# Optimization experiments

Hardware: AMD Instinct MI355X
Metric: run time of the kernel (lower is better)

Reference implementation:

```python
import math
import jax, jax.numpy as jnp
from jax import lax

D_MODEL = 1024
BATCH = 8
SEQ = 8192
DEPTH = 2
DEC_BATCH = 32
DEC_SEQ = 2048

HEAD_DIM = 64
A_Q_HEADS = 8
A_KV_HEADS = 2
A_GROUP = A_Q_HEADS // A_KV_HEADS
WINDOW = 128
BLOCK = 128
B_HEADS = 4
ATTN_HEADS = A_Q_HEADS + B_HEADS
NUM_BUCKETS = 32
MAX_DISTANCE = 128
C_WIDTH = 512
D_WIDTH = 512
SHORT_CONV = 3
CONF_CONV = 31
FFN_HIDDEN = ((8 * D_MODEL // 3 + 255) // 256) * 256
EPS = 1e-6

A_Q_W = A_Q_HEADS * HEAD_DIM
A_KV_W = A_KV_HEADS * HEAD_DIM
B_QK_W = B_HEADS * 2 * HEAD_DIM
B_V_W = B_HEADS * 2 * HEAD_DIM
ATTN_IN = A_Q_W + 2 * A_KV_W + 2 * B_QK_W + B_V_W
ATTN_OUT = A_Q_W + B_V_W
ATTN_SPLITS = [A_Q_W, A_Q_W + A_KV_W, A_Q_W + 2 * A_KV_W,
               A_Q_W + 2 * A_KV_W + B_QK_W, A_Q_W + 2 * A_KV_W + 2 * B_QK_W]
CONV_IN = 3 * C_WIDTH + 2 * D_WIDTH
CONV_OUT = C_WIDTH + D_WIDTH
N_EVEN = (DEPTH + 1) // 2
N_ODD = DEPTH // 2


def rms_norm(x, g):
    xf = x.astype(jnp.float32)
    y = xf * lax.rsqrt(jnp.mean(xf * xf, axis=-1, keepdims=True) + EPS) * g.astype(jnp.float32)
    return y.astype(x.dtype)


def layer_norm(x, g, b):
    xf = x.astype(jnp.float32)
    mu = jnp.mean(xf, axis=-1, keepdims=True)
    xc = xf - mu
    var = jnp.mean(xc * xc, axis=-1, keepdims=True)
    y = xc * lax.rsqrt(var + EPS) * g.astype(jnp.float32) + b.astype(jnp.float32)
    return y.astype(x.dtype)


def rel_bucket(rel):
    half = NUM_BUCKETS // 2
    max_exact = half // 2
    n = jnp.abs(rel)
    large = max_exact + (jnp.log(jnp.maximum(n, 1).astype(jnp.float32) / max_exact)
                         / math.log(MAX_DISTANCE / max_exact) * (half - max_exact)).astype(jnp.int32)
    large = jnp.minimum(large, half - 1)
    return jnp.where(rel > 0, half, 0) + jnp.where(n < max_exact, n, large)


def depthwise_conv(x, w):
    width, ch = w.shape
    return lax.conv_general_dilated(
        x, w[:, None, :].astype(x.dtype), window_strides=(1,),
        padding=[(width // 2, width // 2)],
        dimension_numbers=('NWC', 'WIO', 'NWC'), feature_group_count=ch)


def windowed_gqa(q, k, v, bias_table, sink):
    bsz, s_len = q.shape[0], q.shape[1]
    nb = s_len // BLOCK
    qb = q.reshape(bsz, nb, BLOCK, A_KV_HEADS, A_GROUP, HEAD_DIM)

    def band(t):
        tp = jnp.pad(t, ((0, 0), (BLOCK, BLOCK), (0, 0), (0, 0)))
        tp = tp.reshape(bsz, nb + 2, BLOCK, A_KV_HEADS, HEAD_DIM)
        return jnp.concatenate([tp[:, :-2], tp[:, 1:-1], tp[:, 2:]], axis=2)

    kb, vb = band(k), band(v)
    rel = (jnp.arange(3 * BLOCK)[None, :] - BLOCK) - jnp.arange(BLOCK)[:, None]
    bias = bias_table[rel_bucket(rel)].astype(jnp.float32)
    bias = bias.transpose(2, 0, 1).reshape(A_KV_HEADS, A_GROUP, BLOCK, 3 * BLOCK)
    key_pos = jnp.arange(nb)[:, None] * BLOCK - BLOCK + jnp.arange(3 * BLOCK)[None, :]
    valid = (key_pos >= 0) & (key_pos < s_len)
    mask = (jnp.abs(rel) <= WINDOW)[None, :, :] & valid[:, None, :]
    s = jnp.einsum('bnqhgd,bnkhd->bnhgqk', qb, kb).astype(jnp.float32) * (HEAD_DIM ** -0.5) + bias
    s = jnp.where(mask[None, :, None, None], s, -1e30)
    sk = sink.astype(jnp.float32).reshape(A_KV_HEADS, A_GROUP)[None, None, :, :, None, None]
    m = jnp.maximum(jnp.max(s, axis=-1, keepdims=True), sk)
    e = jnp.exp(s - m)
    p = e / (jnp.sum(e, axis=-1, keepdims=True) + jnp.exp(sk - m))
    o = jnp.einsum('bnhgqk,bnkhd->bnqhgd', p.astype(v.dtype), vb)
    return o.reshape(bsz, s_len, A_Q_HEADS * HEAD_DIM)


def differential_attention(q, k, v, bias_table, lam, subln_g, layer):
    bsz, s_len = q.shape[0], q.shape[1]
    nb = s_len // BLOCK
    lam_init = 0.8 - 0.6 * math.exp(-0.3 * layer)
    lf = lam.astype(jnp.float32)
    lam_full = jnp.exp(jnp.sum(lf[0] * lf[1])) - jnp.exp(jnp.sum(lf[2] * lf[3])) + lam_init
    k_pos = jnp.arange(s_len)
    qblocks = q.reshape(bsz, nb, BLOCK, B_HEADS, 2, HEAD_DIM).transpose(1, 0, 2, 3, 4, 5)

    def block(args):
        qblk, n = args
        q_pos = n * BLOCK + jnp.arange(BLOCK)
        bias = bias_table[rel_bucket(k_pos[None, :] - q_pos[:, None])].astype(jnp.float32)
        bias = bias.transpose(2, 0, 1)[None, :, None]
        s = jnp.einsum('bqhcd,bkhcd->bhcqk', qblk, k).astype(jnp.float32) * (HEAD_DIM ** -0.5) + bias
        p = jax.nn.softmax(s, axis=-1)
        p = p[:, :, 0] - lam_full * p[:, :, 1]
        return jnp.einsum('bhqk,bkhe->bqhe', p.astype(v.dtype), v)

    o = lax.map(block, (qblocks, jnp.arange(nb)))
    o = o.transpose(1, 0, 2, 3, 4).reshape(bsz, s_len, B_HEADS, 2 * HEAD_DIM)
    o = rms_norm(o, subln_g) * (1.0 - lam_init)
    return o.reshape(bsz, s_len, B_HEADS * 2 * HEAD_DIM)


def attention_mixer(h, w_in, w_out, a_qn, a_kn, a_sink, b_qn, b_kn, b_lam, b_subln, rel_bias, layer):
    bsz, s_len, _ = h.shape
    proj = h @ w_in
    qa, ka, va, qb, kb, vb = jnp.split(proj, ATTN_SPLITS, axis=-1)
    qa = rms_norm(qa.reshape(bsz, s_len, A_Q_HEADS, HEAD_DIM), a_qn)
    ka = rms_norm(ka.reshape(bsz, s_len, A_KV_HEADS, HEAD_DIM), a_kn)
    va = va.reshape(bsz, s_len, A_KV_HEADS, HEAD_DIM)
    ya = windowed_gqa(qa, ka, va, rel_bias[:, :A_Q_HEADS], a_sink)
    qb = rms_norm(qb.reshape(bsz, s_len, B_HEADS, 2, HEAD_DIM), b_qn)
    kb = rms_norm(kb.reshape(bsz, s_len, B_HEADS, 2, HEAD_DIM), b_kn)
    vb = vb.reshape(bsz, s_len, B_HEADS, 2 * HEAD_DIM)
    yb = differential_attention(qb, kb, vb, rel_bias[:, A_Q_HEADS:], b_lam, b_subln, layer)
    return jnp.concatenate([ya, yb], axis=-1) @ w_out


def conv_mixer(h, w_in, w_out, sc_w, dw_w, dw_b, ln_g, ln_b):
    proj = h @ w_in
    gb, gc, xc, conf = jnp.split(proj, [C_WIDTH, 2 * C_WIDTH, 3 * C_WIDTH], axis=-1)
    yc = gb * depthwise_conv(gc * xc, sc_w)
    a, gate = jnp.split(conf, 2, axis=-1)
    u = a * jax.nn.sigmoid(gate)
    u = depthwise_conv(u, dw_w) + dw_b
    u = jax.nn.silu(layer_norm(u, ln_g, ln_b))
    return jnp.concatenate([yc, u], axis=-1) @ w_out


def swiglu(h, w_gate, w_up, w_down):
    return (jax.nn.silu(h @ w_gate) * (h @ w_up)) @ w_down


def encoder_trunk(x, rel_bias, mix_norm, ffn_norm, w_gate, w_up, w_down,
                  attn_w_in, attn_w_out, a_q_norm, a_k_norm, a_sink,
                  b_q_norm, b_k_norm, b_lambda, b_subln,
                  conv_w_in, conv_w_out, short_conv_w, conf_dw_w, conf_dw_b, conf_ln_g, conf_ln_b):
    for l in range(DEPTH):
        i = l // 2
        h = rms_norm(x, mix_norm[l])
        if l % 2 == 0:
            mix = attention_mixer(h, attn_w_in[i], attn_w_out[i], a_q_norm[i], a_k_norm[i], a_sink[i],
                                  b_q_norm[i], b_k_norm[i], b_lambda[i], b_subln[i], rel_bias, l)
        else:
            mix = conv_mixer(h, conv_w_in[i], conv_w_out[i], short_conv_w[i], conf_dw_w[i],
                             conf_dw_b[i], conf_ln_g[i], conf_ln_b[i])
        x = x + mix
        x = x + swiglu(rms_norm(x, ffn_norm[l]), w_gate[l], w_up[l], w_down[l])
    return x


def setup_inputs(seed: int = 0) -> dict:
    key = jax.random.key(seed)
    ks = jax.random.split(key, 24)
    f32 = jnp.float32
    nrm = lambda k, shape, scale: jax.random.normal(k, shape, f32) * scale
    gain = lambda k, shape: 1.0 + 0.05 * jax.random.normal(k, shape, f32)
    return {
        "x_prompt": nrm(ks[0], (BATCH, SEQ, D_MODEL), 1.0),
        "x_sample": nrm(ks[1], (DEC_BATCH, DEC_SEQ, D_MODEL), 1.0),
        "rel_bias": nrm(ks[2], (NUM_BUCKETS, ATTN_HEADS), 0.5),
        "mix_norm": gain(ks[3], (DEPTH, D_MODEL)),
        "ffn_norm": gain(ks[4], (DEPTH, D_MODEL)),
        "w_gate": nrm(ks[5], (DEPTH, D_MODEL, FFN_HIDDEN), D_MODEL ** -0.5),
        "w_up": nrm(ks[6], (DEPTH, D_MODEL, FFN_HIDDEN), D_MODEL ** -0.5),
        "w_down": nrm(ks[7], (DEPTH, FFN_HIDDEN, D_MODEL), FFN_HIDDEN ** -0.5),
        "attn_w_in": nrm(ks[8], (N_EVEN, D_MODEL, ATTN_IN), D_MODEL ** -0.5),
        "attn_w_out": nrm(ks[9], (N_EVEN, ATTN_OUT, D_MODEL), ATTN_OUT ** -0.5),
        "a_q_norm": gain(ks[10], (N_EVEN, HEAD_DIM)),
        "a_k_norm": gain(ks[11], (N_EVEN, HEAD_DIM)),
        "a_sink": nrm(ks[12], (N_EVEN, A_Q_HEADS), 0.5),
        "b_q_norm": gain(ks[13], (N_EVEN, HEAD_DIM)),
        "b_k_norm": gain(ks[14], (N_EVEN, HEAD_DIM)),
        "b_lambda": nrm(ks[15], (N_EVEN, 4, HEAD_DIM), 0.1),
        "b_subln": gain(ks[16], (N_EVEN, 2 * HEAD_DIM)),
        "conv_w_in": nrm(ks[17], (N_ODD, D_MODEL, CONV_IN), D_MODEL ** -0.5),
        "conv_w_out": nrm(ks[18], (N_ODD, CONV_OUT, D_MODEL), CONV_OUT ** -0.5),
        "short_conv_w": nrm(ks[19], (N_ODD, SHORT_CONV, C_WIDTH), SHORT_CONV ** -0.5),
        "conf_dw_w": nrm(ks[20], (N_ODD, CONF_CONV, D_WIDTH), CONF_CONV ** -0.5),
        "conf_dw_b": nrm(ks[21], (N_ODD, D_WIDTH), 0.02),
        "conf_ln_g": gain(ks[22], (N_ODD, D_WIDTH)),
        "conf_ln_b": nrm(ks[23], (N_ODD, D_WIDTH), 0.02),
    }


def reference(x_prompt, x_sample, rel_bias, mix_norm, ffn_norm, w_gate, w_up, w_down,
              attn_w_in, attn_w_out, a_q_norm, a_k_norm, a_sink,
              b_q_norm, b_k_norm, b_lambda, b_subln,
              conv_w_in, conv_w_out, short_conv_w, conf_dw_w, conf_dw_b, conf_ln_g, conf_ln_b):
    y_prompt = encoder_trunk(x_prompt, rel_bias, mix_norm, ffn_norm, w_gate, w_up, w_down,
                             attn_w_in, attn_w_out, a_q_norm, a_k_norm, a_sink,
                             b_q_norm, b_k_norm, b_lambda, b_subln,
                             conv_w_in, conv_w_out, short_conv_w, conf_dw_w, conf_dw_b, conf_ln_g, conf_ln_b)
    y_sample = encoder_trunk(x_sample, rel_bias, mix_norm, ffn_norm, w_gate, w_up, w_down,
                             attn_w_in, attn_w_out, a_q_norm, a_k_norm, a_sink,
                             b_q_norm, b_k_norm, b_lambda, b_subln,
                             conv_w_in, conv_w_out, short_conv_w, conf_dw_w, conf_dw_b, conf_ln_g, conf_ln_b)
    return (y_prompt, y_sample)
```

## Files before the change

kernel.hip:

```cpp
#include <hip/hip_runtime.h>
#include <hip/hip_cooperative_groups.h>
#include <cstdio>
#include <cstdint>
namespace cg = cooperative_groups;
#ifndef PROBE_ATT
#define PROBE_ATT 1
#endif
#ifndef MK_N_LAUNCHES
#define MK_N_LAUNCHES 1
#endif
namespace pg8 {
#define PG8_LAS __attribute__((address_space(3)))
typedef unsigned short bf16_t;
typedef short bf16x8 __attribute__((ext_vector_type(8)));
typedef float f32x4 __attribute__((ext_vector_type(4)));
typedef unsigned u32x4 __attribute__((ext_vector_type(4)));
constexpr int BM = 256, BK = 64, HALF = 128, HTB = HALF * BK * 2  , STAGE_BYTES = 8 * HTB, NXCD = 8, WGM = 8;

__host__ __device__ __forceinline__ int lds_byte(int r, int c) { const int st = (r >> 4) * 2 + (c >> 5), rr = r & 15, cc = c & 31, ob = rr * 64 + cc * 2; return st * 1024 + (ob ^ (((ob >> 9) & 1) << 5)); }
__host__ __device__ __forceinline__ void stage_rc(int b, int& R, int& C) { const int st = b / 1024, sb = b % 1024, swz = sb ^ (((sb >> 9) & 1) << 5); R = (st >> 1) * 16 + swz / 64; C = (st & 1) * 32 + (swz % 64) / 2; }
__host__ __device__ __forceinline__ int perm32(int rho) { const int n = rho >> 4, i = rho & 15; return 8 * (i >> 2) + 4 * n + (i & 3); }

struct Unit { int pm, pn; };
struct Gemm { const bf16_t* A; const bf16_t* Bt; int M, N, K; };

struct StaticOrder {
    int nM, nN, nwg, G, c;
    __host__ __device__ void init(int M, int N, int G_, int c_) { nM = M / BM; nN = N / BM; nwg = nM * nN; G = G_; c = c_; }
    __host__ __device__ bool next(int i, Unit& u) const {
        const long L = (long)i * G + c; if (L >= nwg) return false;
        int wgid = (int)L; { const int q = nwg / NXCD, r = nwg % NXCD, xcd = wgid % NXCD, off = wgid / NXCD; wgid = (xcd < r ? xcd * (q + 1) : r * (q + 1) + (xcd - r) * q) + off; }
        const int nig = WGM * nN, gid = wgid / nig, fm = gid * WGM, gsz = (nM - fm) < WGM ? (nM - fm) : WGM;
        u.pm = fm + ((wgid % nig) % gsz); u.pn = (wgid % nig) / gsz; return true;
    }
    __device__ __forceinline__ void a_ready(const Unit&) const {}
    __device__ __forceinline__ void done(const Unit&) const {}
};

__device__ __forceinline__ unsigned cvt_pk_bf16(float lo, float hi) { unsigned r; asm volatile("v_cvt_pk_bf16_f32 %0, %1, %2" : "=v"(r) : "v"(lo), "v"(hi)); return r; }
typedef float f32x2 __attribute__((ext_vector_type(2)));
typedef unsigned u32x2 __attribute__((ext_vector_type(2)));
__device__ __forceinline__ float bf_lo(unsigned w) { return __uint_as_float(w << 16); }
__device__ __forceinline__ float bf_hi(unsigned w) { return __uint_as_float(w & 0xffff0000u); }
__device__ __forceinline__ float row_rstd(const float* ssq, int row) {
    const f32x4* p = (const f32x4*)(ssq + (size_t)row * 16);
    const f32x4 a = p[0], b = p[1], c = p[2], d = p[3];
    const float s = ((a[0] + a[1]) + (a[2] + a[3])) + ((b[0] + b[1]) + (b[2] + b[3])) + ((c[0] + c[1]) + (c[2] + c[3])) + ((d[0] + d[1]) + (d[2] + d[3]));
    return __builtin_amdgcn_rsqf(s * (1.0f / 1024.0f) + 1e-6f);
}
__device__ __forceinline__ float fast_sigmoid(float x) { return __builtin_amdgcn_rcpf(1.0f + __expf(-x)); }

constexpr int QKW = 1664;
constexpr int VT_PITCH = 131072 + 128;
constexpr float C2Q = 0.125f * 1.4426950408889634f;

struct EpiQKV {
    static constexpr bool PERM = true, AFTER_DRAIN = false;
    bf16_t* QK; bf16_t* VT; const float* ssq; const float* aq; const float* ak; const float* bq; const float* bk; PG8_LAS unsigned char* xlds;
    __device__ __forceinline__ void operator()(const f32x4 (&acc)[2][2][4][2], const Unit& u, int wr, int wc, int fr, int fq) const {
        const int L = u.pn * 256 + wc * 64;
        int kind; const float* gain = nullptr; float scale = 1.f; int ccol = 0, vrow = 0;
        if (L < 512) { kind = 0; gain = aq; scale = C2Q; ccol = L; }
        else if (L < 640) { kind = 0; gain = ak; ccol = L; }
        else if (L < 768) { kind = 1; vrow = L - 640; }
        else if (L < 1280) { kind = 0; gain = bq; scale = C2Q; ccol = L - 128; }
        else if (L < 1792) { kind = 0; gain = bk; ccol = L - 128; }
        else { kind = 1; vrow = L - 1792 + 128; }
        if (kind == 0) {
            f32x4 gv[2][2];
#pragma unroll
            for (int bj = 0; bj < 2; ++bj)
#pragma unroll
                for (int n = 0; n < 2; ++n) gv[bj][n] = *(const f32x4*)(gain + 32 * bj + 8 * fq + 4 * n);
#pragma unroll
            for (int ai = 0; ai < 2; ++ai)
#pragma unroll
                for (int m = 0; m < 4; ++m) {
                    const int row = u.pm * BM + ai * HALF + wr * 64 + m * 16 + fr;
                    const float rs = row_rstd(ssq, row);
                    float ss = 0.f;
#pragma unroll
                    for (int bj = 0; bj < 2; ++bj)
#pragma unroll
                        for (int n = 0; n < 2; ++n) { const f32x4 v = acc[ai][bj][m][n] * rs; ss += (v[0] * v[0] + v[1] * v[1]) + (v[2] * v[2] + v[3] * v[3]); }
                    ss += __shfl_xor(ss, 16); ss += __shfl_xor(ss, 32);
                    const float f = rs * __builtin_amdgcn_rsqf(ss * (1.0f / 64.0f) + 1e-6f) * scale;
                    bf16_t* rowp = QK + ((size_t)((row >> 6) * 26 + (ccol >> 6)) * 64 + (row & 63)) * 64 + 8 * fq;
#pragma unroll
                    for (int bj = 0; bj < 2; ++bj) {
                        const f32x4 v0 = acc[ai][bj][m][0] * f * gv[bj][0], v1 = acc[ai][bj][m][1] * f * gv[bj][1];
                        u32x4 w; w.x = cvt_pk_bf16(v0[0], v0[1]); w.y = cvt_pk_bf16(v0[2], v0[3]); w.z = cvt_pk_bf16(v1[0], v1[1]); w.w = cvt_pk_bf16(v1[2], v1[3]);
                        *(u32x4*)(rowp + 32 * bj) = w;
                    }
                }
        } else {
            PG8_LAS unsigned char* xl = xlds + (wr * 4 + wc) * 2048;
            const int lane = fq * 16 + fr;
#pragma unroll
            for (int ai = 0; ai < 2; ++ai) {
                float rs[4];
#pragma unroll
                for (int m = 0; m < 4; ++m) rs[m] = row_rstd(ssq, u.pm * BM + ai * HALF + wr * 64 + m * 16 + fr);
                const size_t tb = (size_t)(u.pm * 4 + ai * 2 + wr) * 640;
#pragma unroll
                for (int bj = 0; bj < 2; ++bj)
#pragma unroll
                    for (int n = 0; n < 2; ++n) {
#pragma unroll
                        for (int m = 0; m < 4; ++m) {
                            const f32x4 v = acc[ai][bj][m][n] * rs[m];
                            const unsigned w0 = cvt_pk_bf16(v[0], v[1]), w1 = cvt_pk_bf16(v[2], v[3]);
                            PG8_LAS bf16_t* q = (PG8_LAS bf16_t*)(xl + (4 * fq) * 128 + (16 * m + fr) * 2);
                            q[0] = (bf16_t)(w0 & 0xffffu); q[64] = (bf16_t)(w0 >> 16); q[128] = (bf16_t)(w1 & 0xffffu); q[192] = (bf16_t)(w1 >> 16);
                        }
                        asm volatile("s_waitcnt lgkmcnt(0)" ::: "memory");
                        const int c16 = lane >> 2, part = lane & 3;
                        const u32x4 a = *(const PG8_LAS u32x4*)(xl + c16 * 128 + part * 32), b = *(const PG8_LAS u32x4*)(xl + c16 * 128 + part * 32 + 16);
                        bf16_t* gp = VT + (tb + vrow + 32 * bj + 8 * (c16 >> 2) + 4 * n + (c16 & 3)) * 64 + part * 16;
                        *(u32x4*)gp = a; *(u32x4*)(gp + 8) = b;
                        asm volatile("s_waitcnt lgkmcnt(0)" ::: "memory");
                    }
            }
        }
    }
};

template <bool FINAL> struct EpiRes {
    static constexpr bool PERM = true, AFTER_DRAIN = false;
    bf16_t* X; float* out; float* ssq;
    __device__ __forceinline__ void operator()(const f32x4 (&acc)[2][2][4][2], const Unit& u, int wr, int wc, int fr, int fq) const {
        const int col0 = u.pn * BM + wc * 32 + 8 * fq;
#pragma unroll
        for (int ai = 0; ai < 2; ++ai)
#pragma unroll
            for (int m = 0; m < 4; ++m) {
                const int row = u.pm * BM + ai * HALF + wr * 64 + m * 16 + fr;
                float ss = 0.f;
#pragma unroll
                for (int bj = 0; bj < 2; ++bj) {
                    bf16_t* xp = X + (size_t)row * 1024 + col0 + bj * HALF;
                    const u32x4 xv = *(const u32x4*)xp;
                    f32x4 y0 = acc[ai][bj][m][0], y1 = acc[ai][bj][m][1];
                    y0[0] += bf_lo(xv.x); y0[1] += bf_hi(xv.x); y0[2] += bf_lo(xv.y); y0[3] += bf_hi(xv.y);
                    y1[0] += bf_lo(xv.z); y1[1] += bf_hi(xv.z); y1[2] += bf_lo(xv.w); y1[3] += bf_hi(xv.w);
                    if (FINAL) {
                        float* op = out + (size_t)row * 1024 + col0 + bj * HALF;
                        *(f32x4*)op = y0; *(f32x4*)(op + 4) = y1;
                    } else {
                        u32x4 w; w.x = cvt_pk_bf16(y0[0], y0[1]); w.y = cvt_pk_bf16(y0[2], y0[3]); w.z = cvt_pk_bf16(y1[0], y1[1]); w.w = cvt_pk_bf16(y1[2], y1[3]);
                        *(u32x4*)xp = w;
                        ss += (y0[0] * y0[0] + y0[1] * y0[1]) + (y0[2] * y0[2] + y0[3] * y0[3]) + (y1[0] * y1[0] + y1[1] * y1[1]) + (y1[2] * y1[2] + y1[3] * y1[3]);
                    }
                }
                if (!FINAL) {
                    ss += __shfl_xor(ss, 16); ss += __shfl_xor(ss, 32);
                    if (fq == 0) ssq[(size_t)row * 16 + u.pn * 4 + wc] = ss;
                }
            }
    }
};

struct EpiGlu {
    static constexpr bool PERM = true, AFTER_DRAIN = false;
    bf16_t* H; const float* ssq;
    __device__ __forceinline__ void operator()(const f32x4 (&acc)[2][2][4][2], const Unit& u, int wr, int wc, int fr, int fq) const {
        const int col0 = u.pn * HALF + wc * 32 + 8 * fq;
#pragma unroll
        for (int ai = 0; ai < 2; ++ai)
#pragma unroll
            for (int m = 0; m < 4; ++m) {
                const int row = u.pm * BM + ai * HALF + wr * 64 + m * 16 + fr;
                const float rs = row_rstd(ssq, row);
                float h[8];
#pragma unroll
                for (int n = 0; n < 2; ++n)
#pragma unroll
                    for (int i = 0; i < 4; ++i) { const float g = acc[ai][0][m][n][i] * rs, up = acc[ai][1][m][n][i] * rs; h[4 * n + i] = g * up * fast_sigmoid(g); }
                u32x4 w; w.x = cvt_pk_bf16(h[0], h[1]); w.y = cvt_pk_bf16(h[2], h[3]); w.z = cvt_pk_bf16(h[4], h[5]); w.w = cvt_pk_bf16(h[6], h[7]);
                *(u32x4*)(H + (size_t)row * 2816 + col0) = w;
            }
    }
};

struct EpiConvIn {
    static constexpr bool PERM = true, AFTER_DRAIN = false;
    bf16_t* O; const float* ssq;
    __device__ __forceinline__ void operator()(const f32x4 (&acc)[2][2][4][2], const Unit& u, int wr, int wc, int fr, int fq) const {
#pragma unroll
        for (int ai = 0; ai < 2; ++ai)
#pragma unroll
            for (int m = 0; m < 4; ++m) {
                const int row = u.pm * BM + ai * HALF + wr * 64 + m * 16 + fr;
                const float rs = row_rstd(ssq, row);
                bf16_t* rp = O + (size_t)row * 1536 + wc * 32 + 8 * fq;
                if (u.pn < 2) {
#pragma unroll
                    for (int bj = 0; bj < 2; ++bj) {
                        const f32x4 v0 = acc[ai][bj][m][0] * rs, v1 = acc[ai][bj][m][1] * rs;
                        u32x4 w; w.x = cvt_pk_bf16(v0[0], v0[1]); w.y = cvt_pk_bf16(v0[2], v0[3]); w.z = cvt_pk_bf16(v1[0], v1[1]); w.w = cvt_pk_bf16(v1[2], v1[3]);
                        *(u32x4*)(rp + u.pn * BM + bj * HALF) = w;
                    }
                } else {
                    float h[8];
                    const bool glu = u.pn >= 6;
#pragma unroll
                    for (int n = 0; n < 2; ++n)
#pragma unroll
                        for (int i = 0; i < 4; ++i) { const float a = acc[ai][0][m][n][i] * rs, b = acc[ai][1][m][n][i] * rs; h[4 * n + i] = glu ? a * fast_sigmoid(b) : a * b; }
                    u32x4 w; w.x = cvt_pk_bf16(h[0], h[1]); w.y = cvt_pk_bf16(h[2], h[3]); w.z = cvt_pk_bf16(h[4], h[5]); w.w = cvt_pk_bf16(h[6], h[7]);
                    *(u32x4*)(rp + 512 + (u.pn - 2) * HALF) = w;
                }
            }
    }
};

struct EpiPlain {
    static constexpr bool PERM = true, AFTER_DRAIN = false;
    bf16_t* O; int ldc; const float* ssq;
    __device__ __forceinline__ void operator()(const f32x4 (&acc)[2][2][4][2], const Unit& u, int wr, int wc, int fr, int fq) const {
        const int col0 = u.pn * BM + wc * 32 + 8 * fq;
#pragma unroll
        for (int ai = 0; ai < 2; ++ai)
#pragma unroll
            for (int m = 0; m < 4; ++m) {
                const int row = u.pm * BM + ai * HALF + wr * 64 + m * 16 + fr;
                const float rs = row_rstd(ssq, row);
// ... 101 lines not shown
        if (!has_next) break;
#pragma unroll
        for (int a = 0; a < 2; ++a)
#pragma unroll
            for (int b = 0; b < 2; ++b)
#pragma unroll
                for (int m = 0; m < 4; ++m)
#pragma unroll
                    for (int n = 0; n < 2; ++n) acc[a][b][m][n] = (f32x4){0.f, 0.f, 0.f, 0.f};
        cur = nxt; cA = nA; cB = nB; ++ui;
        if constexpr (ALIGN_EPI) { if (wr == 1) PG8_BAR; }
    }
    PG8_WAIT_V(0);
    if constexpr (!ALIGN_EPI) { if (wr == 0) PG8_BAR; }
    PG8_BAR;
    if constexpr (Epi::AFTER_DRAIN) { E.fused(acc, cur, wr, wc, fr, fq, lds, wid, lane); S.done(cur); }
#undef PG8_SA
#undef PG8_SB
#undef PG8_STAGE
#undef PG8_LDA
#undef PG8_LDB
#undef PG8_MMA
#undef PG8_WAIT_V
#undef PG8_WAIT_L
#undef PG8_BAR
#undef PG8_SCHED
}
}
namespace att {
using pg8::bf16_t; using pg8::bf16x8; using pg8::f32x4; using pg8::u32x4; using pg8::u32x2; using pg8::cvt_pk_bf16; using pg8::QKW; using pg8::VT_PITCH;
typedef float f32x16 __attribute__((ext_vector_type(16)));
#define ALAS __attribute__((address_space(3)))
constexpr int OFF_K0 = 0, OFF_K1 = 8192, OFF_V = 16384, STAGE = 32768, NSTG = 4, OFF_LUT = NSTG * STAGE;
constexpr int ATT_LDS = OFF_LUT + 12 * 260 * 4;
__device__ __forceinline__ int pi32(int r) { return (r & ~12) | ((r & 4) << 1) | ((r & 8) >> 1); }
__device__ __forceinline__ int t5_bucket(int rel) {
    const int n = rel < 0 ? -rel : rel;
    int b = n < 8 ? n : (n < 12 ? 8 : n < 16 ? 9 : n < 23 ? 10 : n < 32 ? 11 : n < 46 ? 12 : n < 64 ? 13 : n < 91 ? 14 : 15);
    return b + (rel > 0 ? 16 : 0);
}

__device__ __forceinline__ void glds16(const void* gsrc, unsigned lds_dst) { unsigned keep;
    asm volatile("s_mov_b32 %0, m0\n\ts_mov_b32 m0, %2\n\ts_nop 0\n\tglobal_load_lds_dwordx4 %1, off\n\ts_mov_b32 m0, %0" : "=&s"(keep) : "v"(gsrc), "s"(lds_dst) : "memory"); }
__device__ __forceinline__ float fadd_s(float a, float b) { float r; asm("v_add_f32_e32 %0, %1, %2" : "=v"(r) : "v"(a), "v"(b)); return r; }
__device__ __forceinline__ float max3_s(float a, float b, float c) { float r; asm("v_max3_f32 %0, %1, %2, %3" : "=v"(r) : "v"(a), "v"(b), "v"(c)); return r; }
template <int N> __device__ __forceinline__ void wait_bar() { asm volatile("s_waitcnt vmcnt(%0) lgkmcnt(0)\n\ts_barrier" :: "n"(N) : "memory"); }

template <bool WIN>
__device__ __forceinline__ void attn_unit(ALAS unsigned char* lds, const bf16_t* __restrict__ QK, const bf16_t* __restrict__ VT, bf16_t* __restrict__ Y,
                                          const float* __restrict__ rel_bias, const float* __restrict__ sinkp, const float* __restrict__ subln, float lam,
                                          int seq_base, int S, int q0, int hsel) {
    constexpr float LOG2E = 1.4426950408889634f;
    constexpr int NDB = WIN ? 2 : 4;
    const int tid = threadIdx.x, lane = tid & 63, l31 = lane & 31, hi = lane >> 5;
    const int wid = __builtin_amdgcn_readfirstlane(tid >> 6), half = wid >> 2, wq = wid & 3;
    const int qw = q0 + 32 * wq;
    int qcol, kcol0, kcol1, vrow0, bhead;
    if (WIN) { qcol = (2 * hsel + half) * 64; kcol0 = 512 + (hsel >> 1) * 64; kcol1 = kcol0; vrow0 = (hsel >> 1) * 64; bhead = 2 * hsel; }
    else { qcol = 640 + (2 * hsel + half) * 64; kcol0 = 1152 + (2 * hsel) * 64; kcol1 = kcol0 + 64; vrow0 = 128 + hsel * 128; bhead = 8 + hsel; }
    const ALAS float* lut = (const ALAS float*)(lds + OFF_LUT) + (WIN ? (bhead + half) : bhead) * 260;

    const int t_lo = WIN ? (q0 >= 128 ? (q0 - 128) / 64 : 0) : 0;
    const int t_hi = WIN ? ((q0 + 256) / 64 < S / 64 ? (q0 + 256) / 64 : S / 64) : S / 64;
    const int NT = t_hi - t_lo;
    const unsigned ldsb = (unsigned)(uintptr_t)lds;
    const int drow = 8 * wid + (lane >> 3), dch = (lane & 7) ^ ((4 * wid + (lane >> 4)) & 7);
    const bf16_t* kg = QK + ((size_t)((seq_base >> 6) + t_lo) * 26 * 64 + drow) * 64 + dch * 8 + kcol0 * 64;
// ... 132 lines not shown
    if (WIN) {
        bf16_t* yp = Y + orow + (2 * hsel + half) * 64 + 4 * hi;
#pragma unroll
        for (int db = 0; db < NDB; ++db)
#pragma unroll
            for (int g = 0; g < 4; ++g) {
                u32x2 w; w.x = cvt_pk_bf16(o[db][4 * g] * inv, o[db][4 * g + 1] * inv); w.y = cvt_pk_bf16(o[db][4 * g + 2] * inv, o[db][4 * g + 3] * inv);
                *(u32x2*)(yp + 32 * db + 8 * g) = w;
            }
    } else {
        ALAS f32x4* xch = (ALAS f32x4*)lds + (size_t)wq * 1024 + l31;
        if (half == 1) {
#pragma unroll
            for (int db = 0; db < NDB; ++db)
#pragma unroll
                for (int g = 0; g < 4; ++g) { f32x4 v; v[0] = o[db][4 * g] * inv; v[1] = o[db][4 * g + 1] * inv; v[2] = o[db][4 * g + 2] * inv; v[3] = o[db][4 * g + 3] * inv;
                    xch[(8 * db + 2 * g + hi) * 32] = v; }
        }
        __syncthreads();
        if (half == 0) {
            float ss = 0.f;
#pragma unroll
            for (int db = 0; db < NDB; ++db)
#pragma unroll
                for (int g = 0; g < 4; ++g) { const f32x4 v = xch[(8 * db + 2 * g + hi) * 32];
#pragma unroll
                    for (int i = 0; i < 4; ++i) { const float x = o[db][4 * g + i] * inv - lam * v[i]; o[db][4 * g + i] = x; ss += x * x; } }
            ss += __shfl_xor(ss, 32);
            const float rn = __builtin_amdgcn_rsqf(ss * (1.0f / 128.0f) + 1e-6f) * 0.8f;
            bf16_t* yp = Y + orow + 512 + hsel * 128 + 4 * hi;
#pragma unroll
            for (int db = 0; db < NDB; ++db)
#pragma unroll
                for (int g = 0; g < 4; ++g) { const f32x4 gsc = *(const f32x4*)(subln + 32 * db + 8 * g + 4 * hi);
                    u32x2 w; w.x = cvt_pk_bf16(o[db][4 * g] * rn * gsc[0], o[db][4 * g + 1] * rn * gsc[1]); w.y = cvt_pk_bf16(o[db][4 * g + 2] * rn * gsc[2], o[db][4 * g + 3] * rn * gsc[3]);
                    *(u32x2*)(yp + 32 * db + 8 * g) = w; }
        }
        __syncthreads();
    }
}

__device__ __forceinline__ void attn_phase(ALAS unsigned char* lds, const bf16_t* QK, const bf16_t* VT, bf16_t* Y, const float* rel_bias, const float* sinkp, const float* subln, const float* blam) {
    float lam;
    { const int lane = threadIdx.x & 63; float a = blam[lane] * blam[64 + lane], b = blam[128 + lane] * blam[192 + lane];
#pragma unroll
      for (int o = 1; o < 64; o <<= 1) { a += __shfl_xor(a, o); b += __shfl_xor(b, o); }
      lam = __expf(a) - __expf(b) + 0.2f; }
    { constexpr float LOG2E = 1.4426950408889634f; ALAS float* lutw = (ALAS float*)(lds + OFF_LUT);
      for (int i = threadIdx.x; i < 12 * 257; i += 512) { const int hh = i / 257, ri = i - hh * 257; lutw[hh * 260 + ri] = rel_bias[t5_bucket(ri - 128) * 12 + hh] * LOG2E; }
      __syncthreads(); }
    const int G = gridDim.x, bx = blockIdx.x;
    for (int u = bx; u < 2048; u += G) { const int qb = u & 63, bh = u >> 6; attn_unit<false>(lds, QK, VT, Y, rel_bias, sinkp, subln, lam, (bh >> 2) * 8192, 8192, qb * 128, bh & 3); }
    for (int u = bx; u < 2048; u += G) { const int qb = u & 15, bh = u >> 4; attn_unit<false>(lds, QK, VT, Y, rel_bias, sinkp, subln, lam, 65536 + (bh >> 2) * 2048, 2048, qb * 128, bh & 3); }
    for (int u = bx; u < 4096; u += G) { const int hp = u & 3, qb = u >> 2;
        const int row0 = qb * 128; int seq_base, S;
        if (row0 < 65536) { seq_base = row0 & ~8191; S = 8192; } else { seq_base = row0 & ~2047; S = 2048; }
        attn_unit<true>(lds, QK, VT, Y, rel_bias, sinkp, subln, lam, seq_base, S, row0 - seq_base, hp); }
}
}

namespace cv {
using pg8::bf16_t; using pg8::f32x4; using pg8::u32x4; using pg8::cvt_pk_bf16; using pg8::bf_lo; using pg8::bf_hi; using pg8::fast_sigmoid;
#define CLAS __attribute__((address_space(3)))
constexpr int T = 32, HALO = 15, ROWS = T + 2 * HALO;
constexpr int OFF_U0 = 0, OFF_U1 = 64 * 1024;
constexpr int CONV_LDS = OFF_U1 + T * 512 * 4;
__device__ __forceinline__ void conv_unit(CLAS unsigned char* lds, const bf16_t* __restrict__ PC, bf16_t* __restrict__ YC, const float* __restrict__ w3, const float* __restrict__ w31,
                                          const float* __restrict__ dwb, const float* __restrict__ lng, const float* __restrict__ lnb, int seq_base, int S, int t0) {
    const int tid = threadIdx.x;
    for (int idx = tid; idx < ROWS * 64; idx += 512) {
        const int j = idx >> 6, v = idx & 63, tok = t0 - HALO + j;
        u32x4 w = (u32x4){0u, 0u, 0u, 0u};
        if (tok >= 0 && tok < S) w = *(const u32x4*)(PC + (size_t)(seq_base + tok) * 1536 + 1024 + v * 8);
        *(CLAS u32x4*)(lds + OFF_U0 + j * 1024 + v * 16) = w;
    }
    __syncthreads();
    const int cp = tid & 255, th = tid >> 8;
    {
        const float wa0 = w3[2 * cp], wa1 = w3[512 + 2 * cp], wa2 = w3[1024 + 2 * cp];
        const float wb0 = w3[2 * cp + 1], wb1 = w3[512 + 2 * cp + 1], wb2 = w3[1024 + 2 * cp + 1];
        const int tb = t0 + 16 * th;
        float p0a = 0.f, p0b = 0.f, p1a, p1b, p2a, p2b;
#define CV_PROD(tok, A, B) do { A = 0.f; B = 0.f; if ((tok) >= 0 && (tok) < S) { const unsigned pp_ = *(const unsigned*)(PC + (size_t)(seq_base + (tok)) * 1536 + 512 + 2 * cp); A = bf_lo(pp_); B = bf_hi(pp_); } } while (0)
        CV_PROD(tb - 1, p0a, p0b); CV_PROD(tb, p1a, p1b);
        for (int i = 0; i < 16; ++i) {
            const int tok = tb + i;
            CV_PROD(tok + 1, p2a, p2b);
            const unsigned gb = *(const unsigned*)(PC + (size_t)(seq_base + tok) * 1536 + 2 * cp);
            const float ya = bf_lo(gb) * (wa0 * p0a + wa1 * p1a + wa2 * p2a), yb = bf_hi(gb) * (wb0 * p0b + wb1 * p1b + wb2 * p2b);
            *(unsigned*)(YC + (size_t)(seq_base + tok) * 1024 + 2 * cp) = cvt_pk_bf16(ya, yb);
            p0a = p1a; p0b = p1b; p1a = p2a; p1b = p2b;
        }
#undef CV_PROD
    }
    {
        float wa[31], wb[31];
#pragma unroll
        for (int j = 0; j < 31; ++j) { wa[j] = w31[j * 512 + 2 * cp]; wb[j] = w31[j * 512 + 2 * cp + 1]; }
        const float ba = dwb[2 * cp], bb = dwb[2 * cp + 1];
        for (int g4 = 0; g4 < 4; ++g4) {
            const int tt = 16 * th + 4 * g4;
            float aa[4], ab[4];
#pragma unroll
            for (int k = 0; k < 4; ++k) { aa[k] = ba; ab[k] = bb; }
            const CLAS unsigned char* up = lds + OFF_U0 + tt * 1024 + cp * 4;
#pragma unroll
            for (int rr = 0; rr < 34; ++rr) {
                const unsigned w = *(const CLAS unsigned*)(up + rr * 1024);
                const float xa = bf_lo(w), xb = bf_hi(w);
#pragma unroll
                for (int k = 0; k < 4; ++k) { const int j = rr - k; if (j >= 0 && j < 31) { aa[k] += wa[j] * xa; ab[k] += wb[j] * xb; } }
            }
#pragma unroll
            for (int k = 0; k < 4; ++k) { typedef float f32x2 __attribute__((ext_vector_type(2))); *(CLAS f32x2*)(lds + OFF_U1 + (tt + k) * 2048 + cp * 8) = (f32x2){aa[k], ab[k]}; }
        }
    }
    __syncthreads();
    {
        const int lane = tid & 63, wid = tid >> 6;
        const f32x4 g0 = *(const f32x4*)(lng + 8 * lane), g1 = *(const f32x4*)(lng + 8 * lane + 4), b0 = *(const f32x4*)(lnb + 8 * lane), b1 = *(const f32x4*)(lnb + 8 * lane + 4);
        for (int k = 0; k < 4; ++k) {
            const int tt = 4 * wid + k;
            const f32x4 x0 = *(const CLAS f32x4*)(lds + OFF_U1 + tt * 2048 + lane * 32), x1 = *(const CLAS f32x4*)(lds + OFF_U1 + tt * 2048 + lane * 32 + 16);
            float s = ((x0[0] + x0[1]) + (x0[2] + x0[3])) + ((x1[0] + x1[1]) + (x1[2] + x1[3]));
#pragma unroll
            for (int o = 1; o < 64; o <<= 1) s += __shfl_xor(s, o);
// ... 81 lines not shown
__device__ __forceinline__ void xcd_barrier(const XcdBarrier& b) {
    asm volatile("s_waitcnt vmcnt(0)" ::: "memory");
    __syncthreads();
    if (threadIdx.x == 0) {
        unsigned* bar = b.bar;
        __builtin_amdgcn_s_waitcnt(0);
        unsigned nloc = b.st[0], nx = b.st[1];
        if (nloc == 0u) { xcd_barrier_complete(bar, b.x, nloc, nx); b.st[0] = nloc; b.st[1] = nx; }
        const unsigned old = xb_add(&bar[XB_XSUB(b.x)], 1u);
        const unsigned gen = old / nloc;
        if (old + 1u == (gen + 1u) * nloc) {
            __builtin_amdgcn_fence(__ATOMIC_RELEASE, "agent");
            asm volatile("s_waitcnt vmcnt(0)" ::: "memory");
            const unsigned og = xb_add(&bar[XB_TOP], 1u);
            const unsigned tg = og / nx;
            if (og + 1u == (tg + 1u) * nx) xb_add(&bar[XB_TOPGEN], 1u);
            else XB_SPIN(xb_ld(&bar[XB_TOPGEN]) == tg, bar);
            __builtin_amdgcn_fence(__ATOMIC_ACQUIRE, "agent");
            xb_add(&bar[XB_XGEN(b.x)], 1u);
            asm volatile("s_waitcnt vmcnt(0)" ::: "memory");
        } else {
            XB_SPIN(xb_ld(&bar[XB_XGEN(b.x)]) == gen, bar);
            __builtin_amdgcn_fence(__ATOMIC_ACQUIRE, "agent");
            asm volatile("s_waitcnt vmcnt(0)" ::: "memory");
        }
    }
    __syncthreads();
}

static_assert(XCD_BAR_WORDS * 4 <= CTL_BYTES, "barrier words");
struct Params { const float* in[24]; float* out; unsigned char* ws; int ph_lo, ph_hi; };

__device__ __forceinline__ void tr_item(const float* __restrict__ W, int ldw, int srccol0, const float* __restrict__ gain, bf16_t* __restrict__ WT, int K, int destrow0, int k0, MLAS float* scr, int lane) {
#pragma unroll 8
    for (int i = 0; i < 32; ++i) { const int kk = 2 * i + (lane >> 5); const float g = gain ? gain[k0 + kk] : 1.0f; scr[kk * 33 + (lane & 31)] = W[(size_t)(k0 + kk) * ldw + srccol0 + (lane & 31)] * g; }
    asm volatile("s_waitcnt lgkmcnt(0)" ::: "memory");
    const int c = lane & 7;
#pragma unroll
    for (int j = 0; j < 4; ++j) { const int n = (lane >> 3) + 8 * j; const MLAS float* s = scr + (8 * c) * 33 + n;
        u32x4 o; o.x = cvt_pk_bf16(s[0 * 33], s[1 * 33]); o.y = cvt_pk_bf16(s[2 * 33], s[3 * 33]); o.z = cvt_pk_bf16(s[4 * 33], s[5 * 33]); o.w = cvt_pk_bf16(s[6 * 33], s[7 * 33]);
        *(u32x4*)(WT + (size_t)(destrow0 + n) * K + k0 + 8 * c) = o; }
    asm volatile("s_waitcnt lgkmcnt(0)" ::: "memory");
}

__device__ __forceinline__ void prologue(const Params& p, MLAS unsigned char* lds) {
    const int tid = threadIdx.x, lane = tid & 63, wave = tid >> 6;
    MLAS float* scr = (MLAS float*)(lds + wave * 16384);
    const int gw = blockIdx.x * 8 + wave, NGW = gridDim.x * 8;
    unsigned char* ws = p.ws;
    constexpr int I_QKV = (NQKV / 32) * (D / 64), I_O = (D / 32) * (D / 64), I_GU = (2 * FF / 32) * (D / 64), I_D = (D / 32) * (FF / 64), I_CI = (NCI / 32) * (D / 64);
    constexpr int NIT = I_QKV + I_O + 2 * I_GU + 2 * I_D + I_CI + I_O;
    for (int it = gw; it < NIT; it += NGW) {
        int r = it;
        if (r < I_QKV) { const int kb = r / (NQKV / 32), nb = r % (NQKV / 32); const int n0 = nb * 32, pn = n0 >> 8, within = n0 & 255, bj = within >> 7, wc = (within & 127) >> 5;
            tr_item(p.in[8], NQKV, 256 * pn + 64 * wc + 32 * bj, p.in[3], (bf16_t*)(ws + WS_WQKV), D, n0, kb * 64, scr, lane); continue; }
        r -= I_QKV;
        if (r < I_O) { const int kb = r / (D / 32), nb = r % (D / 32); tr_item(p.in[9], D, nb * 32, nullptr, (bf16_t*)(ws + WS_WO), D, nb * 32, kb * 64, scr, lane); continue; }
        r -= I_O;
        if (r < 2 * I_GU) { const int l = r / I_GU; r -= l * I_GU; const int kb = r / (2 * FF / 32), nb = r % (2 * FF / 32); const int n0 = nb * 32, pn = n0 >> 8, within = n0 & 255, bj = within >> 7, j = within & 127;
            const float* src = (bj ? p.in[6] : p.in[5]) + (size_t)l * D * FF;
            tr_item(src, FF, 128 * pn + j, p.in[4] + l * D, (bf16_t*)(ws + (l ? WS_WGU1 : WS_WGU0)), D, n0, kb * 64, scr, lane); continue; }
        r -= 2 * I_GU;
        if (r < 2 * I_D) { const int l = r / I_D; r -= l * I_D; const int kb = r / (D / 32), nb = r % (D / 32);
            tr_item(p.in[7] + (size_t)l * FF * D, D, nb * 32, nullptr, (bf16_t*)(ws + (l ? WS_WD1 : WS_WD0)), FF, nb * 32, kb * 64, scr, lane); continue; }
        r -= 2 * I_D;
        if (r < I_CI) { const int kb = r / (NCI / 32), nb = r % (NCI / 32); const int n0 = nb * 32, pn = n0 >> 8, within = n0 & 255, bj = within >> 7, j = within & 127;
            const int src = pn < 2 ? n0 : (pn < 6 ? (bj ? 1024 : 512) + 128 * (pn - 2) + j : (bj ? 2048 : 1536) + 128 * (pn - 6) + j);
            tr_item(p.in[17], NCI, src, p.in[3] + D, (bf16_t*)(ws + WS_WCI), D, n0, kb * 64, scr, lane); continue; }
// ... 113 lines not shown
```

Baseline: 9.502 ms.

## Batch global loads ahead of use in epilogues, conv, attention and prologue

Several code paths now issue their global loads up front instead of interleaving them with compute. GEMM epilogues read all row sum-of-squares values cooperatively across lanes (partial vector loads plus shuffles) rather than each lane reading 16 floats per row, and the residual epilogue preloads its residual tiles. The attention subln gains are staged in LDS, the conv kernels batch their halo and short-conv loads into registers, and the weight transpose prologue hoists its loads and shares gain values by shuffle. The aim is more memory-level parallelism and fewer redundant loads, at the cost of higher register pressure.

Result: faster. 9.215 ms (-3.0%).

```diff
diff --git a/kernel.hip b/kernel.hip
--- a/kernel.hip
+++ b/kernel.hip
@@ -48,6 +48,17 @@
     const float s = ((a[0] + a[1]) + (a[2] + a[3])) + ((b[0] + b[1]) + (b[2] + b[3])) + ((c[0] + c[1]) + (c[2] + c[3])) + ((d[0] + d[1]) + (d[2] + d[3]));
     return __builtin_amdgcn_rsqf(s * (1.0f / 1024.0f) + 1e-6f);
 }
+__device__ __forceinline__ void rows_rstd(const float* ssq, int row0, int fq, float (&rs)[2][4]) {
+    f32x4 pr[2][4];
+#pragma unroll
+    for (int ai = 0; ai < 2; ++ai)
+#pragma unroll
+        for (int m = 0; m < 4; ++m) pr[ai][m] = *(const f32x4*)(ssq + (size_t)(row0 + ai * HALF + m * 16) * 16 + 4 * fq);
+#pragma unroll
+    for (int ai = 0; ai < 2; ++ai)
+#pragma unroll
+        for (int m = 0; m < 4; ++m) { float t = (pr[ai][m][0] + pr[ai][m][1]) + (pr[ai][m][2] + pr[ai][m][3]); t += __shfl_xor(t, 16); t += __shfl_xor(t, 32); rs[ai][m] = __builtin_amdgcn_rsqf(t * (1.0f / 1024.0f) + 1e-6f); }
+}
 __device__ __forceinline__ float fast_sigmoid(float x) { return __builtin_amdgcn_rcpf(1.0f + __expf(-x)); }
 
 constexpr int QKW = 1664;
@@ -72,12 +83,13 @@
             for (int bj = 0; bj < 2; ++bj)
 #pragma unroll
                 for (int n = 0; n < 2; ++n) gv[bj][n] = *(const f32x4*)(gain + 32 * bj + 8 * fq + 4 * n);
+            float rsv[2][4]; rows_rstd(ssq, u.pm * BM + wr * 64 + fr, fq, rsv);
 #pragma unroll
             for (int ai = 0; ai < 2; ++ai)
 #pragma unroll
                 for (int m = 0; m < 4; ++m) {
                     const int row = u.pm * BM + ai * HALF + wr * 64 + m * 16 + fr;
-                    const float rs = row_rstd(ssq, row);
+                    const float rs = rsv[ai][m];
                     float ss = 0.f;
 #pragma unroll
                     for (int bj = 0; bj < 2; ++bj)
@@ -96,11 +108,12 @@
         } else {
             PG8_LAS unsigned char* xl = xlds + (wr * 4 + wc) * 2048;
             const int lane = fq * 16 + fr;
+            float rsv[2][4]; rows_rstd(ssq, u.pm * BM + wr * 64 + fr, fq, rsv);
 #pragma unroll
             for (int ai = 0; ai < 2; ++ai) {
                 float rs[4];
 #pragma unroll
-                for (int m = 0; m < 4; ++m) rs[m] = row_rstd(ssq, u.pm * BM + ai * HALF + wr * 64 + m * 16 + fr);
+                for (int m = 0; m < 4; ++m) rs[m] = rsv[ai][m];
                 const size_t tb = (size_t)(u.pm * 4 + ai * 2 + wr) * 640;
 #pragma unroll
                 for (int bj = 0; bj < 2; ++bj)
@@ -130,6 +143,13 @@
     bf16_t* X; float* out; float* ssq;
     __device__ __forceinline__ void operator()(const f32x4 (&acc)[2][2][4][2], const Unit& u, int wr, int wc, int fr, int fq) const {
         const int col0 = u.pn * BM + wc * 32 + 8 * fq;
+        u32x4 xin[2][4][2];
+#pragma unroll
+        for (int ai = 0; ai < 2; ++ai)
+#pragma unroll
+            for (int m = 0; m < 4; ++m)
+#pragma unroll
+                for (int bj = 0; bj < 2; ++bj) xin[ai][m][bj] = *(const u32x4*)(X + (size_t)(u.pm * BM + ai * HALF + wr * 64 + m * 16 + fr) * 1024 + col0 + bj * HALF);
 #pragma unroll
         for (int ai = 0; ai < 2; ++ai)
 #pragma unroll
@@ -139,7 +159,7 @@
 #pragma unroll
                 for (int bj = 0; bj < 2; ++bj) {
                     bf16_t* xp = X + (size_t)row * 1024 + col0 + bj * HALF;
-                    const u32x4 xv = *(const u32x4*)xp;
+                    const u32x4 xv = xin[ai][m][bj];
                     f32x4 y0 = acc[ai][bj][m][0], y1 = acc[ai][bj][m][1];
                     y0[0] += bf_lo(xv.x); y0[1] += bf_hi(xv.x); y0[2] += bf_lo(xv.y); y0[3] += bf_hi(xv.y);
                     y1[0] += bf_lo(xv.z); y1[1] += bf_hi(xv.z); y1[2] += bf_lo(xv.w); y1[3] += bf_hi(xv.w);
@@ -165,12 +185,13 @@
     bf16_t* H; const float* ssq;
     __device__ __forceinline__ void operator()(const f32x4 (&acc)[2][2][4][2], const Unit& u, int wr, int wc, int fr, int fq) const {
         const int col0 = u.pn * HALF + wc * 32 + 8 * fq;
+        float rsv[2][4]; rows_rstd(ssq, u.pm * BM + wr * 64 + fr, fq, rsv);
 #pragma unroll
         for (int ai = 0; ai < 2; ++ai)
 #pragma unroll
             for (int m = 0; m < 4; ++m) {
                 const int row = u.pm * BM + ai * HALF + wr * 64 + m * 16 + fr;
-                const float rs = row_rstd(ssq, row);
+                const float rs = rsv[ai][m];
                 float h[8];
 #pragma unroll
                 for (int n = 0; n < 2; ++n)
@@ -186,12 +207,13 @@
     static constexpr bool PERM = true, AFTER_DRAIN = false;
     bf16_t* O; const float* ssq;
     __device__ __forceinline__ void operator()(const f32x4 (&acc)[2][2][4][2], const Unit& u, int wr, int wc, int fr, int fq) const {
+        float rsv[2][4]; rows_rstd(ssq, u.pm * BM + wr * 64 + fr, fq, rsv);
 #pragma unroll
         for (int ai = 0; ai < 2; ++ai)
 #pragma unroll
             for (int m = 0; m < 4; ++m) {
                 const int row = u.pm * BM + ai * HALF + wr * 64 + m * 16 + fr;
-                const float rs = row_rstd(ssq, row);
+                const float rs = rsv[ai][m];
                 bf16_t* rp = O + (size_t)row * 1536 + wc * 32 + 8 * fq;
                 if (u.pn < 2) {
 #pragma unroll
@@ -359,7 +381,8 @@
 typedef float f32x16 __attribute__((ext_vector_type(16)));
 #define ALAS __attribute__((address_space(3)))
 constexpr int OFF_K0 = 0, OFF_K1 = 8192, OFF_V = 16384, STAGE = 32768, NSTG = 4, OFF_LUT = NSTG * STAGE;
-constexpr int ATT_LDS = OFF_LUT + 12 * 260 * 4;
+constexpr int OFF_SUB = OFF_LUT + 12 * 260 * 4;
+constexpr int ATT_LDS = OFF_SUB + 512;
 __device__ __forceinline__ int pi32(int r) { return (r & ~12) | ((r & 4) << 1) | ((r & 8) >> 1); }
 __device__ __forceinline__ int t5_bucket(int rel) {
     const int n = rel < 0 ? -rel : rel;
@@ -558,7 +581,7 @@
 #pragma unroll
             for (int db = 0; db < NDB; ++db)
 #pragma unroll
-                for (int g = 0; g < 4; ++g) { const f32x4 gsc = *(const f32x4*)(subln + 32 * db + 8 * g + 4 * hi);
+                for (int g = 0; g < 4; ++g) { const f32x4 gsc = *(const ALAS f32x4*)(lds + OFF_SUB + (32 * db + 8 * g + 4 * hi) * 4);
                     u32x2 w; w.x = cvt_pk_bf16(o[db][4 * g] * rn * gsc[0], o[db][4 * g + 1] * rn * gsc[1]); w.y = cvt_pk_bf16(o[db][4 * g + 2] * rn * gsc[2], o[db][4 * g + 3] * rn * gsc[3]);
                     *(u32x2*)(yp + 32 * db + 8 * g) = w; }
         }
@@ -574,6 +597,7 @@
       lam = __expf(a) - __expf(b) + 0.2f; }
     { constexpr float LOG2E = 1.4426950408889634f; ALAS float* lutw = (ALAS float*)(lds + OFF_LUT);
       for (int i = threadIdx.x; i < 12 * 257; i += 512) { const int hh = i / 257, ri = i - hh * 257; lutw[hh * 260 + ri] = rel_bias[t5_bucket(ri - 128) * 12 + hh] * LOG2E; }
+      if (threadIdx.x < 128) ((ALAS float*)(lds + OFF_SUB))[threadIdx.x] = subln[threadIdx.x];
       __syncthreads(); }
     const int G = gridDim.x, bx = blockIdx.x;
     for (int u = bx; u < 2048; u += G) { const int qb = u & 63, bh = u >> 6; attn_unit<false>(lds, QK, VT, Y, rel_bias, sinkp, subln, lam, (bh >> 2) * 8192, 8192, qb * 128, bh & 3); }
@@ -594,11 +618,15 @@
 __device__ __forceinline__ void conv_unit(CLAS unsigned char* lds, const bf16_t* __restrict__ PC, bf16_t* __restrict__ YC, const float* __restrict__ w3, const float* __restrict__ w31,
                                           const float* __restrict__ dwb, const float* __restrict__ lng, const float* __restrict__ lnb, int seq_base, int S, int t0) {
     const int tid = threadIdx.x;
-    for (int idx = tid; idx < ROWS * 64; idx += 512) {
-        const int j = idx >> 6, v = idx & 63, tok = t0 - HALO + j;
-        u32x4 w = (u32x4){0u, 0u, 0u, 0u};
-        if (tok >= 0 && tok < S) w = *(const u32x4*)(PC + (size_t)(seq_base + tok) * 1536 + 1024 + v * 8);
-        *(CLAS u32x4*)(lds + OFF_U0 + j * 1024 + v * 16) = w;
+    {
+        u32x4 w8[8];
+#pragma unroll
+        for (int it = 0; it < 8; ++it) { const int idx = tid + 512 * it, j = idx >> 6, v = idx & 63, tok = t0 - HALO + j;
+            w8[it] = (u32x4){0u, 0u, 0u, 0u};
+            if (idx < ROWS * 64 && tok >= 0 && tok < S) w8[it] = *(const u32x4*)(PC + (size_t)(seq_base + tok) * 1536 + 1024 + v * 8); }
+#pragma unroll
+        for (int it = 0; it < 8; ++it) { const int idx = tid + 512 * it, j = idx >> 6, v = idx & 63;
+            if (idx < ROWS * 64) *(CLAS u32x4*)(lds + OFF_U0 + j * 1024 + v * 16) = w8[it]; }
     }
     __syncthreads();
     const int cp = tid & 255, th = tid >> 8;
@@ -606,18 +634,17 @@
         const float wa0 = w3[2 * cp], wa1 = w3[512 + 2 * cp], wa2 = w3[1024 + 2 * cp];
         const float wb0 = w3[2 * cp + 1], wb1 = w3[512 + 2 * cp + 1], wb2 = w3[1024 + 2 * cp + 1];
         const int tb = t0 + 16 * th;
-        float p0a = 0.f, p0b = 0.f, p1a, p1b, p2a, p2b;
-#define CV_PROD(tok, A, B) do { A = 0.f; B = 0.f; if ((tok) >= 0 && (tok) < S) { const unsigned pp_ = *(const unsigned*)(PC + (size_t)(seq_base + (tok)) * 1536 + 512 + 2 * cp); A = bf_lo(pp_); B = bf_hi(pp_); } } while (0)
-        CV_PROD(tb - 1, p0a, p0b); CV_PROD(tb, p1a, p1b);
+        unsigned pw[18], gw[16];
+#pragma unroll
+        for (int i = 0; i < 18; ++i) { const int tok = tb - 1 + i; pw[i] = 0u; if (tok >= 0 && tok < S) pw[i] = *(const unsigned*)(PC + (size_t)(seq_base + tok) * 1536 + 512 + 2 * cp); }
+#pragma unroll
+        for (int i = 0; i < 16; ++i) gw[i] = *(const unsigned*)(PC + (size_t)(seq_base + tb + i) * 1536 + 2 * cp);
+#pragma unroll
         for (int i = 0; i < 16; ++i) {
-            const int tok = tb + i;
-            CV_PROD(tok + 1, p2a, p2b);
-            const unsigned gb = *(const unsigned*)(PC + (size_t)(seq_base + tok) * 1536 + 2 * cp);
-            const float ya = bf_lo(gb) * (wa0 * p0a + wa1 * p1a + wa2 * p2a), yb = bf_hi(gb) * (wb0 * p0b + wb1 * p1b + wb2 * p2b);
-            *(unsigned*)(YC + (size_t)(seq_base + tok) * 1024 + 2 * cp) = cvt_pk_bf16(ya, yb);
-            p0a = p1a; p0b = p1b; p1a = p2a; p1b = p2b;
+            const float ya = bf_lo(gw[i]) * (wa0 * bf_lo(pw[i]) + wa1 * bf_lo(pw[i + 1]) + wa2 * bf_lo(pw[i + 2]));
+            const float yb = bf_hi(gw[i]) * (wb0 * bf_hi(pw[i]) + wb1 * bf_hi(pw[i + 1]) + wb2 * bf_hi(pw[i + 2]));
+            *(unsigned*)(YC + (size_t)(seq_base + tb + i) * 1024 + 2 * cp) = cvt_pk_bf16(ya, yb);
         }
-#undef CV_PROD
     }
     {
         float wa[31], wb[31];
@@ -765,8 +792,12 @@
 struct Params { const float* in[24]; float* out; unsigned char* ws; int ph_lo, ph_hi; };
 
 __device__ __forceinline__ void tr_item(const float* __restrict__ W, int ldw, int srccol0, const float* __restrict__ gain, bf16_t* __restrict__ WT, int K, int destrow0, int k0, MLAS float* scr, int lane) {
-#pragma unroll 8
-    for (int i = 0; i < 32; ++i) { const int kk = 2 * i + (lane >> 5); const float g = gain ? gain[k0 + kk] : 1.0f; scr[kk * 33 + (lane & 31)] = W[(size_t)(k0 + kk) * ldw + srccol0 + (lane & 31)] * g; }
+    float wv[32];
+#pragma unroll
+    for (int i = 0; i < 32; ++i) { const int kk = 2 * i + (lane >> 5); wv[i] = W[(size_t)(k0 + kk) * ldw + srccol0 + (lane & 31)]; }
+    const float g0 = gain ? gain[k0 + (lane & 31) * 2] : 1.0f, g1 = gain ? gain[k0 + (lane & 31) * 2 + 1] : 1.0f;
+#pragma unroll
+    for (int i = 0; i < 32; ++i) { const int kk = 2 * i + (lane >> 5); const float ga = __shfl(g0, i), gb = __shfl(g1, i); scr[kk * 33 + (lane & 31)] = wv[i] * ((lane >> 5) ? gb : ga); }
     asm volatile("s_waitcnt lgkmcnt(0)" ::: "memory");
     const int c = lane & 7;
 #pragma unroll
```
